# Performance work log

Hardware: AMD Instinct MI355X
Metric: run time of the kernel (lower is better)

The kernel has to match this reference:

```python
import math
import jax
import jax.numpy as jnp
from jax import lax
import numpy as np

D_MODEL = 1024
BATCH = 4
SEQ = 4096
DEPTH = 1

GRID_W = 64
CTX_LEN = 256
N_DIR = 2
DN_HEADS = 4
DN_HEAD_DIM = 128
DN_WIDTH = DN_HEADS * DN_HEAD_DIM
DN_CHUNK = 64
SHORT_CONV = 3
S5_WIDTH = 512
S5_GROUP = 16
S5_GROUPS = S5_WIDTH // S5_GROUP
S5_STATE = 64
D_FF = 2816
FFN_CONV = 3
N_BRANCH = 2
N_MOD = 6
RMS_EPS = 1e-6
L2_EPS = 1e-6
IN_SIZES = (DN_WIDTH, DN_WIDTH, DN_WIDTH, DN_WIDTH, N_DIR * DN_HEADS, N_DIR * DN_HEADS, S5_WIDTH, D_MODEL, D_MODEL)
IN_COLS = 4 * DN_WIDTH + 2 * N_DIR * DN_HEADS + S5_WIDTH + N_BRANCH * D_MODEL


def rmsnorm(x, w):
    xf = x.astype(jnp.float32)
    y = xf * lax.rsqrt(jnp.mean(xf * xf, axis=-1, keepdims=True) + RMS_EPS)
    return (y * w.astype(jnp.float32)).astype(x.dtype)


def l2norm(x):
    xf = x.astype(jnp.float32)
    return xf * lax.rsqrt(jnp.sum(xf * xf, axis=-1, keepdims=True) + L2_EPS)


def modulate(h, shift, scale):
    return h * (1 + scale) + shift


def flip_if(a, rev, axis):
    return jnp.flip(a, axis=axis) if rev else a


def dw_conv1d(x, w):
    k = w.shape[0]
    pad = k // 2
    t = x.shape[1]
    xp = jnp.pad(x, ((0, 0), (pad, pad), (0, 0)))
    out = xp[:, 0:t] * w[0]
    for j in range(1, k):
        out = out + xp[:, j:j + t] * w[j]
    return out


def dw_conv2d(x, w, rows):
    b, t, ch = x.shape
    img = x.reshape(b, rows, t // rows, ch)
    y = lax.conv_general_dilated(img, w[:, :, None, :].astype(x.dtype), (1, 1), 'SAME',
                                 dimension_numbers=('NHWC', 'HWIO', 'NHWC'), feature_group_count=ch)
    return y.reshape(b, t, ch)


def gated_delta_chunked(q, k, v, g, beta, s0):
    bsz, h, t, _ = q.shape
    dv = v.shape[-1]
    n = t // DN_CHUNK

    def chunks(a):
        return jnp.moveaxis(a.reshape(bsz, h, n, DN_CHUNK, *a.shape[3:]), 2, 0)

    q, k, v, beta = chunks(q), chunks(k), chunks(v), chunks(beta)
    g = jnp.cumsum(chunks(g), axis=-1)
    kb = k * beta[..., None]
    vb = v * beta[..., None]
    idx = jnp.arange(DN_CHUNK)
    incl = idx[:, None] >= idx[None, :]
    strict = idx[:, None] > idx[None, :]
    diff = g[..., :, None] - g[..., None, :]
    decay = jnp.where(incl, jnp.exp(jnp.where(incl, diff, 0.0)), 0.0)
    lmat = jnp.where(strict, jnp.einsum('nbhcd,nbhsd->nbhcs', kb, k) * decay, 0.0)
    rhs = jnp.concatenate([vb, kb * jnp.exp(g)[..., None]], axis=-1)
    sol = lax.linalg.triangular_solve(lmat, rhs, left_side=True, lower=True, unit_diagonal=True)
    u, w = sol[..., :dv], sol[..., dv:]
    a_intra = jnp.einsum('nbhcd,nbhsd->nbhcs', q, k) * decay

    def step(state, xs):
        q_i, k_i, u_i, w_i, g_i, a_i = xs
        v_new = u_i - jnp.einsum('bhck,bhkv->bhcv', w_i, state)
        o = (jnp.einsum('bhck,bhkv->bhcv', q_i * jnp.exp(g_i)[..., None], state)
             + jnp.einsum('bhcs,bhsv->bhcv', a_i, v_new))
        g_last = g_i[..., -1:]
        state = (state * jnp.exp(g_last)[..., None]
                 + jnp.einsum('bhck,bhcv->bhkv', k_i * jnp.exp(g_last - g_i)[..., None], v_new))
        return state, o

    s_fin, o = lax.scan(step, s0, (q, k, u, w, g, a_intra))
    o = jnp.moveaxis(o, 0, 2).reshape(bsz, h, t, dv)
    return s_fin, o


def delta_prep(q, k, v, beta_logit, alpha, conv_w, a_log, dt_bias):
    b, t, _ = q.shape
    qkv = jax.nn.silu(dw_conv1d(jnp.concatenate([q, k, v], axis=-1), conv_w))

    def heads(a):
        return a.reshape(b, t, DN_HEADS, DN_HEAD_DIM).transpose(0, 2, 1, 3)

    qh, kh, vh = [heads(a) for a in jnp.split(qkv, 3, axis=-1)]
    qh = l2norm(qh) * (DN_HEAD_DIM ** -0.5)
    kh = l2norm(kh)
    vh = vh.astype(jnp.float32)

    def per_dir(a):
        return a.astype(jnp.float32).reshape(b, t, N_DIR, DN_HEADS).transpose(0, 2, 3, 1)

    beta = jax.nn.sigmoid(per_dir(beta_logit))
    g = (-jnp.exp(a_log.astype(jnp.float32))[None, :, :, None]
         * jax.nn.softplus(per_dir(alpha) + dt_bias.astype(jnp.float32)[None, :, :, None]))
    return qh, kh, vh, g, beta


def delta_branch(p_ctx, p_lat, conv_w, a_log, dt_bias, norm_w, w_out, need_ctx):
    qc, kc, vc, zc, bc, ac = p_ctx
    ql, kl, vl, zl, bl, al = p_lat
    ctx_in = delta_prep(qc, kc, vc, bc, ac, conv_w, a_log, dt_bias)
    lat_in = delta_prep(ql, kl, vl, bl, al, conv_w, a_log, dt_bias)
    b = ql.shape[0]
    s0 = jnp.zeros((b, DN_HEADS, DN_HEAD_DIM, DN_HEAD_DIM), jnp.float32)
    o_ctx = jnp.zeros_like(ctx_in[2])
    o_lat = jnp.zeros_like(lat_in[2])
    for r in range(N_DIR):
        rev = r == 1
        qh, kh, vh, g, beta = ctx_in
        s_ctx, o = gated_delta_chunked(flip_if(qh, rev, 2), flip_if(kh, rev, 2), flip_if(vh, rev, 2),
                                       flip_if(g[:, r], rev, 2), flip_if(beta[:, r], rev, 2), s0)
        if need_ctx:
            o_ctx = o_ctx + flip_if(o, rev, 2)
        qh, kh, vh, g, beta = lat_in
        _, o = gated_delta_chunked(flip_if(qh, rev, 2), flip_if(kh, rev, 2), flip_if(vh, rev, 2),
                                   flip_if(g[:, r], rev, 2), flip_if(beta[:, r], rev, 2), s_ctx)
        o_lat = o_lat + flip_if(o, rev, 2)

    def post(o, z):
        t = o.shape[2]
        on = rmsnorm(o.transpose(0, 2, 1, 3), norm_w)
        zf = z.astype(jnp.float32).reshape(b, t, DN_HEADS, DN_HEAD_DIM)
        y = (on * jax.nn.silu(zf)).reshape(b, t, DN_WIDTH).astype(z.dtype)
        return y @ w_out

    out_lat = post(o_lat, zl)
    out_ctx = post(o_ctx, zc) if need_ctx else None
    return out_ctx, out_lat


def s5_discretize(a_re, a_im, log_step, b_re, b_im):
    lam = lax.complex(a_re.astype(jnp.float32), a_im.astype(jnp.float32))
    step = jnp.exp(log_step.astype(jnp.float32))[:, None]
    lam_bar = jnp.exp(lam * step)
    bmat = lax.complex(b_re.astype(jnp.float32), b_im.astype(jnp.float32))
    b_bar = ((lam_bar - 1.0) / lam)[..., None] * bmat
    return lam_bar, b_bar


def s5_combine(left, right):
    a_l, b_l = left
    a_r, b_r = right
    return a_r * a_l, a_r * b_l + b_r


def s5_scan(u, lam_bar, b_bar, x0):
    bu = lax.complex(jnp.einsum('btgp,gnp->btgn', u, jnp.real(b_bar)),
                     jnp.einsum('btgp,gnp->btgn', u, jnp.imag(b_bar)))
    bu = bu.at[:, 0].add(lam_bar * x0)
    lam_el = jnp.broadcast_to(lam_bar, bu.shape)
    _, xs = lax.associative_scan(s5_combine, (lam_el, bu), axis=1)
    return xs


def s5_readout(c_re, c_im, xs):
    return (jnp.einsum('gpn,btgn->btgp', c_re, jnp.real(xs))
            - jnp.einsum('gpn,btgn->btgp', c_im, jnp.imag(xs)))


def s5_branch(u_ctx, u_lat, a_re, a_im, log_step, b_re, b_im, c_re, c_im, d_skip,
              w_glu, b_glu, w_out, need_ctx):
    def groups(u):
        return u.astype(jnp.float32).reshape(u.shape[0], u.shape[1], S5_GROUPS, S5_GROUP)

    gc, gl = groups(u_ctx), groups(u_lat)
    dsk = d_skip.astype(jnp.float32).reshape(S5_GROUPS, S5_GROUP)
    y_ctx = dsk * gc
    y_lat = dsk * gl
    x0 = jnp.zeros((gl.shape[0], S5_GROUPS, S5_STATE), jnp.complex64)
    for r in range(N_DIR):
        rev = r == 1
        lam_bar, b_bar = s5_discretize(a_re[r], a_im[r], log_step[r], b_re[r], b_im[r])
        cr = c_re[r].astype(jnp.float32)
        ci = c_im[r].astype(jnp.float32)
        xs_ctx = s5_scan(flip_if(gc, rev, 1), lam_bar, b_bar, x0)
        xs_lat = s5_scan(flip_if(gl, rev, 1), lam_bar, b_bar, xs_ctx[:, -1])
        y_lat = y_lat + flip_if(s5_readout(cr, ci, xs_lat), rev, 1)
        if need_ctx:
            y_ctx = y_ctx + flip_if(s5_readout(cr, ci, xs_ctx), rev, 1)

    def glu_out(y, dtype):
        y = jax.nn.gelu(y.reshape(y.shape[0], y.shape[1], S5_WIDTH)).astype(dtype)
        z = y @ w_glu + b_glu
        y = z[..., :S5_WIDTH] * jax.nn.sigmoid(z[..., S5_WIDTH:])
        return y @ w_out

    out_lat = glu_out(y_lat, u_lat.dtype)
    out_ctx = glu_out(y_ctx, u_ctx.dtype) if need_ctx else None
    return out_ctx, out_lat


def conv_ffn(h, w_up, conv_w, w_down, rows):
    u = dw_conv2d(h @ w_up, conv_w, rows)
    gate, val = jnp.split(u, 2, axis=-1)
    return (jax.nn.silu(gate) * val) @ w_down


def setup_inputs(seed: int = 0) -> dict:
    key = jax.random.key(seed)
    ks = iter(list(jax.random.split(key, 48)))
    f32 = jnp.float32
    L = DEPTH

    def nrm(shape, scale):
        return jax.random.normal(next(ks), shape, f32) * scale

    def gain(shape):
        return 1.0 + nrm(shape, 0.02)

    x = nrm((BATCH, SEQ, D_MODEL), 1.0)
    c = nrm((BATCH, D_MODEL), 1.0)
    ctx = nrm((BATCH, CTX_LEN, D_MODEL), 1.0)
    c_ctx = nrm((D_MODEL,), 1.0)
    w_ada = nrm((L, D_MODEL, N_MOD * D_MODEL), 0.5 * D_MODEL ** -0.5)
    b_ada = nrm((L, N_MOD * D_MODEL), 0.02)
    norm1_w = gain((L, D_MODEL))
    w_in = nrm((L, D_MODEL, IN_COLS), D_MODEL ** -0.5)
    dn_conv_w = nrm((L, SHORT_CONV, 3 * DN_WIDTH), SHORT_CONV ** -0.5)
    dn_a_log = jnp.log(jax.random.uniform(next(ks), (L, N_DIR, DN_HEADS), f32, 1.0, 16.0))
    dt = jnp.exp(jax.random.uniform(next(ks), (L, N_DIR, DN_HEADS), f32, math.log(1e-3), math.log(1e-1)))
    dn_dt_bias = dt + jnp.log(-jnp.expm1(-dt))
    dn_norm_w = gain((L, DN_HEAD_DIM))
    w_a_out = nrm((L, DN_WIDTH, D_MODEL), DN_WIDTH ** -0.5)
    s5_a_re = -0.5 + nrm((L, N_DIR, S5_GROUPS, S5_STATE), 0.01)
    s5_a_im = jnp.pi * jnp.arange(S5_STATE, dtype=f32) + nrm((L, N_DIR, S5_GROUPS, S5_STATE), 0.01)
    s5_log_step = jax.random.uniform(next(ks), (L, N_DIR, S5_GROUPS), f32, math.log(1e-3), math.log(1e-1))
    s5_b_re = nrm((L, N_DIR, S5_GROUPS, S5_STATE, S5_GROUP), (2 * S5_GROUP) ** -0.5)
    s5_b_im = nrm((L, N_DIR, S5_GROUPS, S5_STATE, S5_GROUP), (2 * S5_GROUP) ** -0.5)
    s5_c_re = nrm((L, N_DIR, S5_GROUPS, S5_GROUP, S5_STATE), S5_STATE ** -0.5)
    s5_c_im = nrm((L, N_DIR, S5_GROUPS, S5_GROUP, S5_STATE), S5_STATE ** -0.5)
    s5_d = nrm((L, S5_WIDTH), 0.5)
    w_glu = nrm((L, S5_WIDTH, 2 * S5_WIDTH), S5_WIDTH ** -0.5)
# ... rest of the reference not shown
```

## Files before the change

### kernel.hip

```cpp
#include <hip/hip_runtime.h>
#include <hip/hip_cooperative_groups.h>
#include <cstdio>
#include <cstdint>
namespace cg = cooperative_groups;

#ifndef MULTI_LAUNCH
#define MULTI_LAUNCH 0
#endif

typedef unsigned short u16;
typedef __attribute__((ext_vector_type(8))) short bf16x8;
typedef __attribute__((ext_vector_type(4))) float f32x4;
typedef __attribute__((ext_vector_type(16))) float f32x16;

#define NT 512
constexpr int LDS_BYTES = 131072 + 1024;
constexpr int NPHASE = 18;

constexpr size_t OFF_WT_IN   = 0;
constexpr size_t OFF_WT_AOUT = 9699328;
constexpr size_t OFF_WT_GLU  = 10747904;
constexpr size_t OFF_WT_BOUT = 11796480;
constexpr size_t OFF_WT_O    = 12845056;
constexpr size_t OFF_WT_UP   = 14942208;
constexpr size_t OFF_WT_DOWN = 26476544;
constexpr size_t OFF_MOD     = 32243712;
constexpr size_t OFF_BAR     = 32505856;
constexpr size_t OFF_R2      = 33554432;
constexpr size_t OFF_R1      = 69206016;
constexpr size_t OFF_KTAB    = OFF_R1;
constexpr size_t OFF_MEND    = OFF_R1 + 2097152;
constexpr size_t OFF_MST     = OFF_R1 + 10485760;
constexpr size_t OFF_MINTRA  = OFF_R1 + 18874368;
constexpr size_t OFF_R3      = 104857600;
constexpr size_t OFF_O       = OFF_R3;
constexpr size_t OFF_XIN     = OFF_R3 + 33554432;
// ... 89 lines not shown
            __builtin_amdgcn_fence(__ATOMIC_ACQUIRE, "agent");
            asm volatile("s_waitcnt vmcnt(0)" ::: "memory");
        }
    }
    __syncthreads();
}


typedef __attribute__((ext_vector_type(2))) float f32x2_t;
typedef __attribute__((ext_vector_type(2))) __bf16 bf16x2_t;
__device__ __forceinline__ u16 f2bf(float f) {
  const __bf16 h = (__bf16)f;
  return __builtin_bit_cast(u16, h);
}
__device__ __forceinline__ float bf2f(u16 h) { return __uint_as_float(((uint32_t)h) << 16); }
__device__ __forceinline__ uint32_t pack2(float a, float b) {
  const f32x2_t v = {a, b};
  const bf16x2_t r = __builtin_convertvector(v, bf16x2_t);
  return __builtin_bit_cast(uint32_t, r);
}
__device__ __forceinline__ float lo16(uint32_t w) { return __uint_as_float(w << 16); }
__device__ __forceinline__ float hi16(uint32_t w) { return __uint_as_float(w & 0xffff0000u); }
__device__ __forceinline__ int opq(int v) { asm volatile("" : "+v"(v)); return v; }
__device__ __forceinline__ float sigm(float x) { return 1.f / (1.f + __expf(-x)); }
__device__ __forceinline__ void unpack8(uint4 v, float* f) {
  f[0] = lo16(v.x); f[1] = hi16(v.x); f[2] = lo16(v.y); f[3] = hi16(v.y);
  f[4] = lo16(v.z); f[5] = hi16(v.z); f[6] = lo16(v.w); f[7] = hi16(v.w);
}
__device__ __forceinline__ uint4 pack8(const float* f) {
  uint4 v; v.x = pack2(f[0], f[1]); v.y = pack2(f[2], f[3]); v.z = pack2(f[4], f[5]); v.w = pack2(f[6], f[7]);
  return v;
}
__device__ __forceinline__ float wsum64(float v) {
#pragma unroll
  for (int o = 32; o > 0; o >>= 1) v += __shfl_xor(v, o, 64);
  return v;
}
__device__ __forceinline__ float gelu_tanh(float x) {
  float u = 0.7978845608028654f * (x + 0.044715f * x * x * x);
  float t = 1.f - 2.f / (1.f + __expf(2.f * u));
  return 0.5f * x * (1.f + t);
}

__device__ __forceinline__ void g_frag(const u16* as, const u16* bs, int ks, bf16x8 (&a)[2], bf16x8 (&b)[2]) {
  a[0] = *(const bf16x8*)(as + ks * 16);
  a[1] = *(const bf16x8*)(as + 32 * 72 + ks * 16);
// ... 42 lines not shown
    *(uint4*)(bs_) = S##4;                                                   \
    *(uint4*)(bs_ + 64 * 72) = S##5;                                         \
  }
#define G_STEP(S, BUF, kt_)                                                               \
  {                                                                                       \
    const u16* as = As + ((BUF) * 256 + wm * 64 + fr) * 72 + fq * 8;                      \
    const u16* bs = Bs + ((BUF) * 128 + wn * 64 + fr) * 72 + fq * 8;                      \
    bf16x8 fa0[2], fb0[2], fa1[2], fb1[2], fa2[2], fb2[2];                                \
    g_frag(as, bs, 0, fa0, fb0);                                                          \
    g_frag(as, bs, 1, fa1, fb1);                                                          \
    __builtin_amdgcn_sched_barrier(0);                                                    \
    G_STORE(S, (BUF) ^ 1)                                                                 \
    G_LOAD(S, (kt_) + 4)                                                                  \
    __builtin_amdgcn_sched_barrier(0);                                                    \
    g_frag(as, bs, 2, fa2, fb2);                                                          \
    __builtin_amdgcn_sched_barrier(0);                                                    \
    g_mma(fa0, fb0, acc);                                                                 \
    __builtin_amdgcn_sched_barrier(0);                                                    \
    g_frag(as, bs, 3, fa0, fb0);                                                          \
    __builtin_amdgcn_sched_barrier(0);                                                    \
    g_mma(fa1, fb1, acc);                                                                 \
    g_mma(fa2, fb2, acc);                                                                 \
    g_mma(fa0, fb0, acc);                                                                 \
    __syncthreads();                                                                      \
  }
  G_LOAD(p, 0)
  __syncthreads();
  G_STORE(p, 0)
  G_LOAD(q, 1)
  G_LOAD(r, 2)
  G_LOAD(p, 3)
  __syncthreads();
  for (int kt = 0; kt < nk; kt += 6) {
    G_STEP(q, 0, kt)
    G_STEP(r, 1, kt + 1)
    if (kt + 2 < nk) {
      G_STEP(p, 0, kt + 2)
      G_STEP(q, 1, kt + 3)
    }
    if (kt + 4 < nk) {
      G_STEP(r, 0, kt + 4)
      G_STEP(p, 1, kt + 5)
    }
  }
#undef G_STEP
#undef G_LOAD
#undef G_STORE
}

__device__ __forceinline__ void acc_zero(f32x16 (&acc)[2][2]) {
#pragma unroll
  for (int i = 0; i < 2; ++i)
#pragma unroll
    for (int j = 0; j < 2; ++j)
#pragma unroll
// ... 14 lines not shown
      if (r < 2048) return r;
      if (r < 2560) return 2064 + (r - 2048);
      if (r < 2576) return 2048 + (r - 2560);
      if (r < 2688) return -1;
      if (r < 3712) return 2576 + (r - 2688);
      return 3600 + (r - 3712);
    case 2: {
      int tile = r >> 7, wn = (r >> 6) & 1, wi = r & 63;
      return (wi < 32) ? (tile * 64 + wn * 32 + wi) : (512 + tile * 64 + wn * 32 + (wi - 32));
    }
    case 5: {
      int hh = r / 2816, cc = r % 2816;
      return (cc < 1408) ? (hh * 1408 + cc) : (2816 + hh * 1408 + (cc - 1408));
    }
    default: return r;
  }
}

__device__ __forceinline__ void convert_item(const float* __restrict__ src, int K, int N, u16* __restrict__ dst, int which, int item, char* lds) {
  float* tile = (float*)lds;
  const int tid = opq(threadIdx.x);
  const int kb = K >> 8;
  const int r0 = (item / kb) * 64, k0 = (item % kb) * 256;
  __syncthreads();
  {
    const int n4 = (tid & 15) * 4, kk = tid >> 4;
    const int sc = srccol(which, r0 + n4);
    float4 v[8];
#pragma unroll
    for (int it = 0; it < 8; ++it) {
      const int k = kk + 32 * it;
      v[it] = (sc >= 0) ? *(const float4*)(src + (size_t)(k0 + k) * N + sc) : make_float4(0.f, 0.f, 0.f, 0.f);
    }
#pragma unroll
    for (int it = 0; it < 8; ++it) {
      const int k = kk + 32 * it;
      tile[(n4 + 0) * 257 + k] = v[it].x; tile[(n4 + 1) * 257 + k] = v[it].y;
      tile[(n4 + 2) * 257 + k] = v[it].z; tile[(n4 + 3) * 257 + k] = v[it].w;
    }
  }
  __syncthreads();
  {
    const int ks = (tid & 31) * 8, rr = tid >> 5;
#pragma unroll
    for (int it = 0; it < 4; ++it) {
      const int row = rr + 16 * it;
      float f[8];
#pragma unroll
      for (int e = 0; e < 8; ++e) f[e] = tile[row * 257 + ks + e];
      *(uint4*)(dst + (size_t)(r0 + row) * K + k0 + ks) = pack8(f);
    }
  }
}

__device__ __forceinline__ void mod_item(const Params& P, int item, char* lds) {
  float* sc = (float*)lds;
  float* red = sc + 5 * 1024;
  const int tid = opq(threadIdx.x);
  __syncthreads();
  for (int i = tid; i < 5 * 1024; i += NT) {
    const int r = i >> 10, k = i & 1023;
    float v = (r < 4) ? P.c[r * 1024 + k] : P.c_ctx[k];
    sc[i] = v * sigm(v);
  }
  __syncthreads();
  const int nn = tid & 31, kg = tid >> 5;
  const int n = item * 32 + nn;
  float a0 = 0, a1 = 0, a2 = 0, a3 = 0, a4 = 0;
  for (int kk = 0; kk < 64; ++kk) {
    const int k = kg * 64 + kk;
    const float wv = P.w_ada[(size_t)k * 6144 + n];
    a0 += sc[k] * wv; a1 += sc[1024 + k] * wv; a2 += sc[2048 + k] * wv; a3 += sc[3072 + k] * wv; a4 += sc[4096 + k] * wv;
  }
  red[(kg * 5 + 0) * 32 + nn] = a0; red[(kg * 5 + 1) * 32 + nn] = a1; red[(kg * 5 + 2) * 32 + nn] = a2;
  red[(kg * 5 + 3) * 32 + nn] = a3; red[(kg * 5 + 4) * 32 + nn] = a4;
  __syncthreads();
  if (tid < 160) {
    const int r = tid >> 5, n2 = tid & 31;
    float s = 0.f;
#pragma unroll
    for (int g = 0; g < 16; ++g) s += red[(g * 5 + r) * 32 + n2];
    float* MOD = (float*)(P.ws + OFF_MOD);
    MOD[r * 6144 + item * 32 + n2] = s + P.b_ada[item * 32 + n2];
  }
}

__device__ __forceinline__ void lam_pow(float step, float are, float aim, int e, float& pr, float& pi) {
  const float mag = expf((float)e * step * are);
  double ang = (double)e * (double)step * (double)aim;
  ang -= 6.283185307179586476925 * rint(ang * 0.15915494309189533577);
  float s, c;
  __sincosf((float)ang, &s, &c);
  pr = mag * c; pi = mag * s;
}

__device__ __forceinline__ void s5tab_item(const Params& P, int item, char* lds) {
  const int tid = opq(threadIdx.x);
  const int tau = item & 31, g = (item >> 5) & 31, r = item >> 10;
  float* cfr = (float*)lds;
  float* cfi = cfr + 64;
  float* p0r = cfi + 64;
  float* p0i = p0r + 64;
  float* p1r = p0i + 64;
  float* p1i = p1r + 64;
  float* Gr = p1i + 64;
  float* Gi = Gr + 1024;
  float* Cr = Gi + 1024;
  float* Ci = Cr + 1024;
  const int rg = r * 32 + g;
  __syncthreads();
  if (tid < 64) {
    const int n = tid;
    const float step = expf(P.s5_log_step[rg]);
    const float are = P.s5_a_re[rg * 64 + n], aim = P.s5_a_im[rg * 64 + n];
    const float za = step * are;
    double zb = (double)step * (double)aim;
    zb -= 6.283185307179586476925 * rint(zb * 0.15915494309189533577);
    float sb, cb, sh, ch;
    __sincosf((float)zb, &sb, &cb);
    __sincosf((float)(0.5 * zb), &sh, &ch);
    const float em1 = expm1f(za);
    const float re1 = em1 * cb - 2.f * sh * sh;
    const float im1 = (1.f + em1) * sb;
    const float den = are * are + aim * aim;
    cfr[n] = (re1 * are + im1 * aim) / den;
    cfi[n] = (im1 * are - re1 * aim) / den;
    float pr, pi;
    lam_pow(step, are, aim, tau, pr, pi);
    p0r[n] = pr; p0i[n] = pi;
    lam_pow(step, are, aim, tau + 1, pr, pi);
    p1r[n] = pr; p1i[n] = pi;
  }
  for (int i = tid; i < 1024; i += NT) {
    Cr[i] = P.s5_c_re[(size_t)rg * 1024 + i];
    Ci[i] = P.s5_c_im[(size_t)rg * 1024 + i];
  }
  __syncthreads();
  for (int i = tid; i < 1024; i += NT) {
    const int n = i >> 4;
    const float br = P.s5_b_re[(size_t)rg * 1024 + i], bi = P.s5_b_im[(size_t)rg * 1024 + i];
    const float tr = cfr[n] * br - cfi[n] * bi, ti = cfr[n] * bi + cfi[n] * br;
    Gr[i] = p0r[n] * tr - p0i[n] * ti;
    Gi[i] = p0r[n] * ti + p0i[n] * tr;
  }
  __syncthreads();
  u16* MEND = (u16*)(P.ws + OFF_MEND);
  u16* MST = (u16*)(P.ws + OFF_MST);
  float* KTAB = (float*)(P.ws + OFF_KTAB);
  {
    const int ii = (r == 0) ? (31 - tau) : tau;
    for (int i = tid; i < 2048; i += NT) {
      const int part = i >> 10, n = (i >> 4) & 63, pi_ = i & 15;
      const float v = part ? Gi[n * 16 + pi_] : Gr[n * 16 + pi_];
      MEND[((size_t)g * 256 + r * 128 + part * 64 + n) * 512 + ii * 16 + pi_] = f2bf(v);
    }
  }
  if (tid < 256) {
    const int po = tid >> 4, pi_ = tid & 15;
    float s = 0.f;
    for (int n = 0; n < 64; ++n) s += Cr[po * 64 + n] * Gr[n * 16 + pi_] - Ci[po * 64 + n] * Gi[n * 16 + pi_];
    KTAB[(((size_t)rg) * 32 + tau) * 256 + tid] = s;
  }
  {
    const int jj = (r == 0) ? tau : (31 - tau);
    for (int i = tid; i < 2048; i += NT) {
      const int po = i >> 7, part = (i >> 6) & 1, n = i & 63;
      const float cr = Cr[po * 64 + n], ci = Ci[po * 64 + n];
      const float v = part ? -(cr * p1i[n] + ci * p1r[n]) : (cr * p1r[n] - ci * p1i[n]);
// ... 806 lines not shown
#pragma unroll
    for (int p = 0; p < 64; ++p) Wg[p * 128] = f2bf(-sol[p]);
  }
}

__device__ __forceinline__ void delta_prep_item(const Params& P, int item, char* lds) {
  const int tid = opq(threadIdx.x), lane = tid & 63, wv = tid >> 6, fr = lane & 15, fq = lane >> 4;
  const int cid = item >> 2, h = item & 3;
  const int row0 = cid * 64;
  int seq_lo, seq_hi;
  if (cid < 256) { seq_lo = (cid >> 6) * 4096; seq_hi = seq_lo + 4096; }
  else { seq_lo = 16384 + ((cid - 256) >> 2) * 256; seq_hi = seq_lo + 256; }
  u16* Qs = (u16*)(lds + opq(0));
  u16* Ks = (u16*)(lds + opq(17408));
  u16* Vs = (u16*)(lds + opq(34816));
  float* KKs = (float*)(lds + opq(52224));
  float* QKs = (float*)(lds + opq(69632));
  float* Lt = (float*)(lds + opq(87040));
  float* gtok = (float*)(lds + opq(119808));
  float* btok = gtok + 128;
  float* gcp = btok + 128;
  float* bpp = gcp + 128;
  u16* QKN = (u16*)((char*)P.out + OFF_QKN);
  __syncthreads();
  {
    const int j = tid >> 3, sg = tid & 7;
    const int row = row0 + j;
    const bool hm = (row - 1 >= seq_lo), hp = (row + 1 < seq_hi);
    const u16* qkv = (const u16*)(P.ws + OFF_R3);
#pragma unroll
    for (int s = 0; s < 3; ++s) {
      const int col = s * 512 + h * 128 + sg * 16;
      const u16* p0 = qkv + (size_t)row * 1536 + col;
      float y[16];
      float ssq = 0.f;
#pragma unroll
      for (int hh = 0; hh < 2; ++hh) {
        const uint4 c0 = *(const uint4*)(p0 + hh * 8);
        uint4 m0 = *(const uint4*)(p0 - (hm ? 1536 : 0) + hh * 8);
        uint4 n0 = *(const uint4*)(p0 + (hp ? 1536 : 0) + hh * 8);
        m0.x = hm ? m0.x : 0u; m0.y = hm ? m0.y : 0u; m0.z = hm ? m0.z : 0u; m0.w = hm ? m0.w : 0u;
        n0.x = hp ? n0.x : 0u; n0.y = hp ? n0.y : 0u; n0.z = hp ? n0.z : 0u; n0.w = hp ? n0.w : 0u;
        float fc[8], fm[8], fn[8];
        unpack8(c0, fc); unpack8(m0, fm); unpack8(n0, fn);
        const float* cwp = P.dn_conv_w + col + hh * 8;
        float cw0[8], cw1[8], cw2[8];
        {
// ... 16 lines not shown
        ssq += __shfl_xor(ssq, 1, 64); ssq += __shfl_xor(ssq, 2, 64); ssq += __shfl_xor(ssq, 4, 64);
        const float sc = rsqrtf(ssq + 1e-6f) * ((s == 0) ? 0.08838834764831845f : 1.f);
#pragma unroll
        for (int e = 0; e < 16; ++e) y[e] *= sc;
      }
      u16* dl = ((s == 0) ? Qs : ((s == 1) ? Ks : Vs)) + j * 136 + sg * 16;
      const uint4 o0 = pack8(y), o1 = pack8(y + 8);
      *(uint4*)dl = o0; *(uint4*)(dl + 8) = o1;
      if (s < 2) {
        u16* dg = QKN + (size_t)row * 1024 + s * 512 + h * 128 + sg * 16;
        *(uint4*)dg = o0; *(uint4*)(dg + 8) = o1;
      }
    }
  }
  if (tid < 128) {
    const int j = tid & 63, dir = tid >> 6;
    const float* BA = (const float*)(P.ws + OFF_BA) + (size_t)(row0 + j) * 16;
    const float bl = BA[dir * 4 + h], al = BA[8 + dir * 4 + h];
    const float xx = al + P.dn_dt_bias[dir * 4 + h];
    const float sp = (xx > 20.f) ? xx : log1pf(expf(xx));
    gtok[dir * 64 + j] = -expf(P.dn_a_log[dir * 4 + h]) * sp;
    btok[dir * 64 + j] = 1.f / (1.f + expf(-bl));
  }
  __syncthreads();
  if (tid < 128) {
    const int dir = tid >> 6, p = tid & 63;
    const int tk = dir ? (63 - p) : p;
    float a = gtok[dir * 64 + tk];
    const float bv = btok[dir * 64 + tk];
#pragma unroll
    for (int o = 1; o < 64; o <<= 1) {
      const float t = __shfl_up(a, o, 64);
      if (p >= o) a += t;
    }
    gcp[dir * 64 + p] = a;
    bpp[dir * 64 + p] = bv;
  }
  {
#pragma unroll
    for (int q = 0; q < 4; ++q) {
      const int t = wv * 4 + q;
      const int which = t >> 4, mi = (t >> 2) & 3, ni = t & 3;
      const u16* Am = (which ? Qs : Ks) + (mi * 16 + fr) * 136 + fq * 8;
      const u16* Bm = Ks + (ni * 16 + fr) * 136 + fq * 8;
      f32x4 a4 = {0.f, 0.f, 0.f, 0.f};
#pragma unroll
      for (int kk = 0; kk < 4; ++kk)
        a4 = __builtin_amdgcn_mfma_f32_16x16x32_bf16(*(const bf16x8*)(Am + kk * 32), *(const bf16x8*)(Bm + kk * 32), a4, 0, 0, 0);
      float* dst = which ? QKs : KKs;
#pragma unroll
      for (int e = 0; e < 4; ++e) dst[(mi * 16 + fq * 4 + e) * 68 + ni * 16 + fr] = a4[e];
    }
  }
  __syncthreads();
  const int itb = item * 2;
  {
    u16* AQ = (u16*)((char*)P.out + OFF_AQ);
#pragma unroll 8
    for (int idx = tid; idx < 8192; idx += NT) {
      const int dir = idx >> 12, p = (idx >> 6) & 63, s = idx & 63;
      const int tp = dir ? (63 - p) : p, ts = dir ? (63 - s) : s;
      const float dg = gcp[dir * 64 + p] - gcp[dir * 64 + s];
      const float dec = (p >= s) ? __expf(dg) : 0.f;
      AQ[((size_t)(itb + dir) * 64 + p) * 64 + s] = f2bf(QKs[tp * 68 + ts] * dec);
    }
#pragma unroll 8
    for (int idx = tid; idx < 8192; idx += NT) {
      const int dir = idx >> 12, s = (idx >> 6) & 63, p = idx & 63;
      const int tp = dir ? (63 - p) : p, ts = dir ? (63 - s) : s;
      const float dg = gcp[dir * 64 + p] - gcp[dir * 64 + s];
      const float lv = (p > s) ? bpp[dir * 64 + p] * KKs[ts * 68 + tp] * __expf(dg) : 0.f;
      Lt[dir * 4096 + s * 64 + p] = lv;
    }
    if (tid < 128) {
      float* GC = (float*)(P.ws + OFF_GC);
      GC[(size_t)(itb + (tid >> 6)) * 64 + (tid & 63)] = gcp[tid];
    }
  }
  __syncthreads();
  if (tid < 256) solve_cols<0>(P, itb, tid, Lt, bpp, gcp, Vs, Ks);
  else solve_cols<1>(P, itb, tid - 256, Lt, bpp, gcp, Vs, Ks);
}

__device__ __forceinline__ void s5end_tile(const Params& P, int t, char* lds) {
  const int g = t / 6, mt = (t % 6) >> 1, nt = t & 1;
  const int m0 = mt * 256, n0 = nt * 128;
  f32x16 acc[2][2];
  acc_zero(acc);
  gemm_main((const u16*)(P.ws + OFF_U5) + ((size_t)g * 544 + m0) * 512, 512,
            (const u16*)(P.ws + OFF_MEND) + ((size_t)g * 256 + n0) * 512, 512, 512, acc, (u16*)lds);
  TILE_COORDS
  float* E = (float*)(P.ws + OFF_E);
#pragma unroll
  for (int i = 0; i < 2; ++i)
#pragma unroll
    for (int j = 0; j < 2; ++j)
#pragma unroll
      for (int e = 0; e < 16; ++e) {
        const int row = TROW(m0, i, e);
        if (row < 544) E[((size_t)g * 544 + row) * 256 + TCOL(n0, j)] = acc[i][j][e];
      }
}
// ... 8 lines not shown
      a1[kk] = *(const bf16x8*)(Wl + (wq * 16 + fr) * 136 + kk * 32 + fq * 8);
      a2[kk] = *(const bf16x8*)(QTl + (wq * 16 + fr) * 136 + kk * 32 + fq * 8);
    }
    __builtin_amdgcn_sched_barrier(0);
#pragma unroll
    for (int kk = 0; kk < 4; ++kk) {
      av = __builtin_amdgcn_mfma_f32_16x16x32_bf16(a1[kk], bS[kk], av, 0, 0, 0);
      ao = __builtin_amdgcn_mfma_f32_16x16x32_bf16(a2[kk], bS[kk], ao, 0, 0, 0);
    }
  }
  {
    uint2 v; v.x = pack2(av[0], av[1]); v.y = pack2(av[2], av[3]);
    *(uint2*)(VT + (wd * 16 + fr) * 72 + wq * 16 + fq * 4) = v;
  }
  bf16x8 qa[2], k0[2], k1[2];
#pragma unroll
  for (int ks = 0; ks < 2; ++ks) {
    qa[ks] = *(const bf16x8*)(AQl + (wq * 16 + fr) * 72 + ks * 32 + fq * 8);
    k0[ks] = *(const bf16x8*)(KTl + ((2 * wq) * 16 + fr) * 72 + ks * 32 + fq * 8);
    k1[ks] = *(const bf16x8*)(KTl + ((2 * wq + 1) * 16 + fr) * 72 + ks * 32 + fq * 8);
  }
  accS0[0] *= gl; accS0[1] *= gl; accS0[2] *= gl; accS0[3] *= gl;
  accS1[0] *= gl; accS1[1] *= gl; accS1[2] *= gl; accS1[3] *= gl;
  __syncthreads();
  {
    bf16x8 bV[2];
#pragma unroll
    for (int ks = 0; ks < 2; ++ks) bV[ks] = *(const bf16x8*)(VT + (wd * 16 + fr) * 72 + ks * 32 + fq * 8);
#pragma unroll
    for (int ks = 0; ks < 2; ++ks) {
      ao = __builtin_amdgcn_mfma_f32_16x16x32_bf16(qa[ks], bV[ks], ao, 0, 0, 0);
      accS0 = __builtin_amdgcn_mfma_f32_16x16x32_bf16(k0[ks], bV[ks], accS0, 0, 0, 0);
      accS1 = __builtin_amdgcn_mfma_f32_16x16x32_bf16(k1[ks], bV[ks], accS1, 0, 0, 0);
    }
  }
  {
    uint2 v; v.x = pack2(accS0[0], accS0[1]); v.y = pack2(accS0[2], accS0[3]);
    *(uint2*)(ST + (wd * 16 + fr) * 136 + (2 * wq) * 16 + fq * 4) = v;
    v.x = pack2(accS1[0], accS1[1]); v.y = pack2(accS1[2], accS1[3]);
    *(uint2*)(ST + (wd * 16 + fr) * 136 + (2 * wq + 1) * 16 + fq * 4) = v;
  }
}

__device__ __forceinline__ void delta_scan_block(const Params& P, int sb, char* lds) {
  const int tid = opq(threadIdx.x), lane = tid & 63, w = tid >> 6, fr = lane & 15, fq = lane >> 4;
  const int bhd = sb & 31, dvq = sb >> 5;
  const int b = bhd >> 3, h = (bhd >> 1) & 3, dir = bhd & 1;
  const int wd = w & 1, wq = w >> 1;
  const int dv0 = dvq * 32 + wd * 16;
  u16* Wl = (u16*)(lds + opq(0));
  u16* QTl = (u16*)(lds + opq(17408));
  u16* KTl = (u16*)(lds + opq(34816));
  u16* AQl = (u16*)(lds + opq(53248));
  u16* ST = (u16*)(lds + opq(62464));
  u16* VT = (u16*)(lds + opq(71168));
  __syncthreads();
  for (int i = tid; i < 32 * 136 / 2; i += NT) ((uint32_t*)ST)[i] = 0u;
  f32x4 accS0 = {0.f, 0.f, 0.f, 0.f}, accS1 = {0.f, 0.f, 0.f, 0.f};
  const u16* QKN = (const u16*)((const char*)P.out + OFF_QKN);
  const u16* AQg = (const u16*)((const char*)P.out + OFF_AQ);
  const u16* Wg = (const u16*)(P.ws + OFF_R2);
  const u16* UFg = (const u16*)(P.ws + OFF_UF);
  const float* GC = (const float*)(P.ws + OFF_GC);
  u16* Og = (u16*)(P.ws + OFF_O);

#define SC_DECL(S)                                                   \
  uint4 S##w0, S##w1, S##q0, S##q1, S##k0, S##k1, S##a;              \
  float S##gq0, S##gq1, S##gk, S##g63;                               \
  uint2 S##u;                                                        \
  int S##row0 = 0, S##lat = 0;
#define SC_PF_ONE(S, i)                                                                            \
    {                                                                                              \
      const int id = tid + (i) * 512;                                                              \
      const int p = id >> 4, seg = id & 15;                                                        \
      const int tk = dir ? (63 - p) : p;                                                           \
      S##w##i = *(const uint4*)(Wg + it2__ * 8192 + p * 128 + seg * 8);                            \
      S##q##i = *(const uint4*)(QKN + (size_t)(S##row0 + tk) * 1024 + h * 128 + seg * 8);          \
      S##gq##i = GC[it2__ * 64 + p];                                                               \
      const int s = id & 63, sg2 = id >> 6;                                                        \
      const int tks = dir ? (63 - s) : s;                                                          \
      S##k##i = *(const uint4*)(QKN + (size_t)(S##row0 + tks) * 1024 + 512 + h * 128 + sg2 * 8);   \
    }
#define SC_PREFETCH(S, n_)                                                                         \
  {                                                                                                \
    const int n__ = (n_);                                                                          \
    int cid__;                                                                                     \
    if (n__ < 4) { cid__ = 256 + b * 4 + (dir ? (3 - n__) : n__); S##lat = 0; }                    \
    else { const int m__ = n__ - 4; cid__ = b * 64 + (dir ? (63 - m__) : m__); S##lat = 1; }       \
    S##row0 = cid__ * 64;                                                                          \
    const size_t it2__ = (size_t)((cid__ * 4 + h) * 2 + dir);                                      \
    SC_PF_ONE(S, 0)                                                                                \
    SC_PF_ONE(S, 1)                                                                                \
    S##gk = GC[it2__ * 64 + (tid & 63)];                                                           \
    S##g63 = GC[it2__ * 64 + 63];                                                                  \
    S##a = *(const uint4*)(AQg + it2__ * 4096 + (tid >> 3) * 64 + (tid & 7) * 8);                  \
    S##u = *(const uint2*)(UFg + (it2__ * 128 + dv0 + fr) * 64 + wq * 16 + fq * 4);                \
  }
#define SC_STAGE_ONE(S, i)                                                    \
    {                                                                         \
      const int id = tid + (i) * 512;                                         \
      const int p = id >> 4, seg = id & 15;                                   \
      *(uint4*)(Wl + p * 136 + seg * 8) = S##w##i;                            \
      float f[8];                                                             \
      unpack8(S##q##i, f);                                                    \
      const float sq = __expf(S##gq##i);                                      \
      f[0] *= sq; f[1] *= sq; f[2] *= sq; f[3] *= sq; f[4] *= sq; f[5] *= sq; f[6] *= sq; f[7] *= sq; \
      *(uint4*)(QTl + p * 136 + seg * 8) = pack8(f);                          \
      const int s = id & 63, sg2 = id >> 6;                                   \
      unpack8(S##k##i, f);                                                    \
      u16* kd = KTl + (sg2 * 8) * 72 + s;                                     \
      kd[0 * 72] = f2bf(f[0] * sk); kd[1 * 72] = f2bf(f[1] * sk); kd[2 * 72] = f2bf(f[2] * sk); kd[3 * 72] = f2bf(f[3] * sk); \
      kd[4 * 72] = f2bf(f[4] * sk); kd[5 * 72] = f2bf(f[5] * sk); kd[6 * 72] = f2bf(f[6] * sk); kd[7 * 72] = f2bf(f[7] * sk); \
    }
#define SC_STEP(S, n_)                                                                                \
  {                                                                                                   \
    const int cur_row0 = S##row0, cur_lat = S##lat;                                                   \
    const float gl = __expf(S##g63);                                                                  \
    const float sk = __expf(S##g63 - S##gk);                                                          \
    SC_STAGE_ONE(S, 0)                                                                                \
    SC_STAGE_ONE(S, 1)                                                                                \
    *(uint4*)(AQl + (tid >> 3) * 72 + (tid & 7) * 8) = S##a;                                          \
    f32x4 av = f32x4{lo16(S##u.x), hi16(S##u.x), lo16(S##u.y), hi16(S##u.y)};                         \
    f32x4 ao = f32x4{0.f, 0.f, 0.f, 0.f};                                                             \
    __syncthreads();                                                                                  \
    if ((n_) + 2 < 68) SC_PREFETCH(S, (n_) + 2)                                                       \
    scan_chunk(Wl, QTl, KTl, AQl, ST, VT, wd, wq, fr, fq, gl, av, ao, accS0, accS1);                  \
    if (cur_lat) {                                                                                    \
      _Pragma("unroll") for (int e = 0; e < 4; ++e) {                                                 \
        const int p = wq * 16 + fq * 4 + e;                                                           \
        const int tk = dir ? (63 - p) : p;                                                            \
        Og[((size_t)dir * 16384 + cur_row0 + tk) * 512 + h * 128 + dv0 + fr] = f2bf(ao[e]);           \
      }                                                                                               \
    }                                                                                                 \
    __syncthreads();                                                                                  \
  }
  SC_DECL(A)
  SC_DECL(B)
  SC_PREFETCH(A, 0)
  SC_PREFETCH(B, 1)
  for (int n = 0; n < 68; n += 2) {
    SC_STEP(A, n)
    SC_STEP(B, n + 1)
  }
#undef SC_DECL
#undef SC_PF_ONE
#undef SC_PREFETCH
#undef SC_STAGE_ONE
#undef SC_STEP
}

__device__ __forceinline__ void s5_carry_block(const Params& P, int cb) {
  const int idx = cb * NT + opq(threadIdx.x);
  const int n = idx & 63, g = (idx >> 6) & 31, r = (idx >> 11) & 1, b = idx >> 12;
  const int rg = r * 32 + g;
  const float step = expf(P.s5_log_step[rg]);
  float lr, li;
  lam_pow(step, P.s5_a_re[rg * 64 + n], P.s5_a_im[rg * 64 + n], 32, lr, li);
  const float* E = (const float*)(P.ws + OFF_E) + (size_t)g * 544 * 256 + r * 128 + n;
  u16* XIN = (u16*)(P.ws + OFF_XIN) + (size_t)g * 512 * 256 + r * 128 + n;
  float xr = 0.f, xi = 0.f;
  for (int k = 0; k < 8; ++k) {
    const int cc = r ? (7 - k) : k;
    const int row = 512 + b * 8 + cc;
    const float er = E[(size_t)row * 256], ei = E[(size_t)row * 256 + 64];
    const float nr = lr * xr - li * xi + er, ni = lr * xi + li * xr + ei;
    xr = nr; xi = ni;
  }
  for (int k = 0; k < 128; ++k) {
    const int cc = r ? (127 - k) : k;
    const int row = b * 128 + cc;
    XIN[(size_t)row * 256] = f2bf(xr);
    XIN[(size_t)row * 256 + 64] = f2bf(xi);
    const float er = E[(size_t)row * 256], ei = E[(size_t)row * 256 + 64];
    const float nr = lr * xr - li * xi + er, ni = lr * xi + li * xr + ei;
    xr = nr; xi = ni;
  }
}

__device__ __forceinline__ void s5out_tile(const Params& P, int t, char* lds) {
  const int g = t >> 3, mt = (t >> 2) & 1, nt = t & 3;
  const int m0 = mt * 256, n0 = nt * 128;
  f32x16 acc[2][2];
  acc_zero(acc);
  gemm_main((const u16*)(P.ws + OFF_XIN) + ((size_t)g * 512 + m0) * 256, 256,
            (const u16*)(P.ws + OFF_MST) + ((size_t)g * 512 + n0) * 256, 256, 256, acc, (u16*)lds);
  gemm_main((const u16*)(P.ws + OFF_U5) + ((size_t)g * 544 + m0) * 512, 512,
            (const u16*)(P.ws + OFF_MINTRA) + ((size_t)g * 512 + n0) * 512, 512, 512, acc, (u16*)lds);
  TILE_COORDS
  u16* YB = (u16*)(P.ws + OFF_YB);
#pragma unroll
  for (int i = 0; i < 2; ++i)
#pragma unroll
    for (int j = 0; j < 2; ++j)
#pragma unroll
      for (int e = 0; e < 16; ++e) {
        const int row = TROW(m0, i, e), nn = TCOL(n0, j);
        const int token = row * 32 + (nn >> 4);
        YB[(size_t)token * 512 + g * 16 + (nn & 15)] = f2bf(gelu_tanh(acc[i][j][e]));
// ... 441 lines not shown
```

Baseline: 1.620 ms.

## Use LDS-only barriers, explicit vmcnt prefetch waits, and batch S5 carry loads

Replaces __syncthreads with a barrier that waits only on LDS counters. Global loads can now stay in flight across barriers in the GEMM pipeline and the DeltaNet scan. The scan prefetch uses inline-asm global loads with explicit s_waitcnt vmcnt so the next chunk's loads overlap the current chunk's compute. The S5 carry loop also batches eight E loads ahead of its serial recurrence to hide memory latency. In exchange, correctness now relies on hand-managed memory counters, so a wrong count or reordering risks races.

```diff
diff --git a/kernel.hip b/kernel.hip
--- a/kernel.hip
+++ b/kernel.hip
@@ -12,6 +12,8 @@
 typedef __attribute__((ext_vector_type(8))) short bf16x8;
 typedef __attribute__((ext_vector_type(4))) float f32x4;
 typedef __attribute__((ext_vector_type(16))) float f32x16;
+typedef __attribute__((ext_vector_type(4))) unsigned int u32x4;
+typedef __attribute__((ext_vector_type(2))) unsigned int u32x2;
 
 #define NT 512
 constexpr int LDS_BYTES = 131072 + 1024;
@@ -147,6 +149,11 @@
 __device__ __forceinline__ float lo16(uint32_t w) { return __uint_as_float(w << 16); }
 __device__ __forceinline__ float hi16(uint32_t w) { return __uint_as_float(w & 0xffff0000u); }
 __device__ __forceinline__ int opq(int v) { asm volatile("" : "+v"(v)); return v; }
+__device__ __forceinline__ void lds_barrier() {
+  asm volatile("s_waitcnt lgkmcnt(0)" ::: "memory");
+  __builtin_amdgcn_s_barrier();
+  asm volatile("" ::: "memory");
+}
 __device__ __forceinline__ float sigm(float x) { return 1.f / (1.f + __expf(-x)); }
 __device__ __forceinline__ void unpack8(uint4 v, float* f) {
   f[0] = lo16(v.x); f[1] = hi16(v.x); f[2] = lo16(v.y); f[3] = hi16(v.y);
@@ -235,15 +242,15 @@
     g_mma(fa1, fb1, acc);                                                                 \
     g_mma(fa2, fb2, acc);                                                                 \
     g_mma(fa0, fb0, acc);                                                                 \
-    __syncthreads();                                                                      \
+    lds_barrier();                                                                      \
   }
   G_LOAD(p, 0)
-  __syncthreads();
+  lds_barrier();
   G_STORE(p, 0)
   G_LOAD(q, 1)
   G_LOAD(r, 2)
   G_LOAD(p, 3)
-  __syncthreads();
+  lds_barrier();
   for (int kt = 0; kt < nk; kt += 6) {
     G_STEP(q, 0, kt)
     G_STEP(r, 1, kt + 1)
@@ -304,7 +311,7 @@
   const int tid = opq(threadIdx.x);
   const int kb = K >> 8;
   const int r0 = (item / kb) * 64, k0 = (item % kb) * 256;
-  __syncthreads();
+  lds_barrier();
   {
     const int n4 = (tid & 15) * 4, kk = tid >> 4;
     const int sc = srccol(which, r0 + n4);
@@ -321,7 +328,7 @@
       tile[(n4 + 2) * 257 + k] = v[it].z; tile[(n4 + 3) * 257 + k] = v[it].w;
     }
   }
-  __syncthreads();
+  lds_barrier();
   {
     const int ks = (tid & 31) * 8, rr = tid >> 5;
 #pragma unroll
@@ -339,13 +346,13 @@
   float* sc = (float*)lds;
   float* red = sc + 5 * 1024;
   const int tid = opq(threadIdx.x);
-  __syncthreads();
+  lds_barrier();
   for (int i = tid; i < 5 * 1024; i += NT) {
     const int r = i >> 10, k = i & 1023;
     float v = (r < 4) ? P.c[r * 1024 + k] : P.c_ctx[k];
     sc[i] = v * sigm(v);
   }
-  __syncthreads();
+  lds_barrier();
   const int nn = tid & 31, kg = tid >> 5;
   const int n = item * 32 + nn;
   float a0 = 0, a1 = 0, a2 = 0, a3 = 0, a4 = 0;
@@ -356,7 +363,7 @@
   }
   red[(kg * 5 + 0) * 32 + nn] = a0; red[(kg * 5 + 1) * 32 + nn] = a1; red[(kg * 5 + 2) * 32 + nn] = a2;
   red[(kg * 5 + 3) * 32 + nn] = a3; red[(kg * 5 + 4) * 32 + nn] = a4;
-  __syncthreads();
+  lds_barrier();
   if (tid < 160) {
     const int r = tid >> 5, n2 = tid & 31;
     float s = 0.f;
@@ -390,7 +397,7 @@
   float* Cr = Gi + 1024;
   float* Ci = Cr + 1024;
   const int rg = r * 32 + g;
-  __syncthreads();
+  lds_barrier();
   if (tid < 64) {
     const int n = tid;
     const float step = expf(P.s5_log_step[rg]);
@@ -417,7 +424,7 @@
     Cr[i] = P.s5_c_re[(size_t)rg * 1024 + i];
     Ci[i] = P.s5_c_im[(size_t)rg * 1024 + i];
   }
-  __syncthreads();
+  lds_barrier();
   for (int i = tid; i < 1024; i += NT) {
     const int n = i >> 4;
     const float br = P.s5_b_re[(size_t)rg * 1024 + i], bi = P.s5_b_im[(size_t)rg * 1024 + i];
@@ -425,7 +432,7 @@
     Gr[i] = p0r[n] * tr - p0i[n] * ti;
     Gi[i] = p0r[n] * ti + p0i[n] * tr;
   }
-  __syncthreads();
+  lds_barrier();
   u16* MEND = (u16*)(P.ws + OFF_MEND);
   u16* MST = (u16*)(P.ws + OFF_MST);
   float* KTAB = (float*)(P.ws + OFF_KTAB);
@@ -1278,7 +1285,7 @@
   float* gcp = btok + 128;
   float* bpp = gcp + 128;
   u16* QKN = (u16*)((char*)P.out + OFF_QKN);
-  __syncthreads();
+  lds_barrier();
   {
     const int j = tid >> 3, sg = tid & 7;
     const int row = row0 + j;
@@ -1341,7 +1348,7 @@
     gtok[dir * 64 + j] = -expf(P.dn_a_log[dir * 4 + h]) * sp;
     btok[dir * 64 + j] = 1.f / (1.f + expf(-bl));
   }
-  __syncthreads();
+  lds_barrier();
   if (tid < 128) {
     const int dir = tid >> 6, p = tid & 63;
     const int tk = dir ? (63 - p) : p;
@@ -1371,7 +1378,7 @@
       for (int e = 0; e < 4; ++e) dst[(mi * 16 + fq * 4 + e) * 68 + ni * 16 + fr] = a4[e];
     }
   }
-  __syncthreads();
+  lds_barrier();
   const int itb = item * 2;
   {
     u16* AQ = (u16*)((char*)P.out + OFF_AQ);
@@ -1396,7 +1403,7 @@
       GC[(size_t)(itb + (tid >> 6)) * 64 + (tid & 63)] = gcp[tid];
     }
   }
-  __syncthreads();
+  lds_barrier();
   if (tid < 256) solve_cols<0>(P, itb, tid, Lt, bpp, gcp, Vs, Ks);
   else solve_cols<1>(P, itb, tid - 256, Lt, bpp, gcp, Vs, Ks);
 }
@@ -1451,7 +1458,7 @@
   }
   accS0[0] *= gl; accS0[1] *= gl; accS0[2] *= gl; accS0[3] *= gl;
   accS1[0] *= gl; accS1[1] *= gl; accS1[2] *= gl; accS1[3] *= gl;
-  __syncthreads();
+  lds_barrier();
   {
     bf16x8 bV[2];
 #pragma unroll
@@ -1483,7 +1490,7 @@
   u16* AQl = (u16*)(lds + opq(53248));
   u16* ST = (u16*)(lds + opq(62464));
   u16* VT = (u16*)(lds + opq(71168));
-  __syncthreads();
+  lds_barrier();
   for (int i = tid; i < 32 * 136 / 2; i += NT) ((uint32_t*)ST)[i] = 0u;
   f32x4 accS0 = {0.f, 0.f, 0.f, 0.f}, accS1 = {0.f, 0.f, 0.f, 0.f};
   const u16* QKN = (const u16*)((const char*)P.out + OFF_QKN);
@@ -1493,22 +1500,25 @@
   const float* GC = (const float*)(P.ws + OFF_GC);
   u16* Og = (u16*)(P.ws + OFF_O);
 
+#define GLD16(dst, ptr) asm volatile("global_load_dwordx4 %0, %1, off" : "=v"(dst) : "v"(ptr) : "memory")
+#define GLD8(dst, ptr) asm volatile("global_load_dwordx2 %0, %1, off" : "=v"(dst) : "v"(ptr) : "memory")
+#define GLD4(dst, ptr) asm volatile("global_load_dword %0, %1, off" : "=v"(dst) : "v"(ptr) : "memory")
 #define SC_DECL(S)                                                   \
-  uint4 S##w0, S##w1, S##q0, S##q1, S##k0, S##k1, S##a;              \
+  u32x4 S##w0, S##w1, S##q0, S##q1, S##k0, S##k1, S##a;              \
   float S##gq0, S##gq1, S##gk, S##g63;                               \
-  uint2 S##u;                                                        \
+  u32x2 S##u;                                                        \
   int S##row0 = 0, S##lat = 0;
 #define SC_PF_ONE(S, i)                                                                            \
     {                                                                                              \
       const int id = tid + (i) * 512;                                                              \
       const int p = id >> 4, seg = id & 15;                                                        \
       const int tk = dir ? (63 - p) : p;                                                           \
-      S##w##i = *(const uint4*)(Wg + it2__ * 8192 + p * 128 + seg * 8);                            \
-      S##q##i = *(const uint4*)(QKN + (size_t)(S##row0 + tk) * 1024 + h * 128 + seg * 8);          \
-      S##gq##i = GC[it2__ * 64 + p];                                                               \
+      GLD16(S##w##i, Wg + it2__ * 8192 + p * 128 + seg * 8);                                       \
+      GLD16(S##q##i, QKN + (size_t)(S##row0 + tk) * 1024 + h * 128 + seg * 8);                     \
+      GLD4(S##gq##i, GC + it2__ * 64 + p);                                                         \
       const int s = id & 63, sg2 = id >> 6;                                                        \
       const int tks = dir ? (63 - s) : s;                                                          \
-      S##k##i = *(const uint4*)(QKN + (size_t)(S##row0 + tks) * 1024 + 512 + h * 128 + sg2 * 8);   \
+      GLD16(S##k##i, QKN + (size_t)(S##row0 + tks) * 1024 + 512 + h * 128 + sg2 * 8);              \
     }
 #define SC_PREFETCH(S, n_)                                                                         \
   {                                                                                                \
@@ -1520,62 +1530,75 @@
     const size_t it2__ = (size_t)((cid__ * 4 + h) * 2 + dir);                                      \
     SC_PF_ONE(S, 0)                                                                                \
     SC_PF_ONE(S, 1)                                                                                \
-    S##gk = GC[it2__ * 64 + (tid & 63)];                                                           \
-    S##g63 = GC[it2__ * 64 + 63];                                                                  \
-    S##a = *(const uint4*)(AQg + it2__ * 4096 + (tid >> 3) * 64 + (tid & 7) * 8);                  \
-    S##u = *(const uint2*)(UFg + (it2__ * 128 + dv0 + fr) * 64 + wq * 16 + fq * 4);                \
-  }
+    GLD4(S##gk, GC + it2__ * 64 + (tid & 63));                                                     \
+    GLD4(S##g63, GC + it2__ * 64 + 63);                                                            \
+    GLD16(S##a, AQg + it2__ * 4096 + (tid >> 3) * 64 + (tid & 7) * 8);                             \
+    GLD8(S##u, UFg + (it2__ * 128 + dv0 + fr) * 64 + wq * 16 + fq * 4);                            \
+  }
+#define SC_WAIT(S, CNT)                                                                            \
+  asm volatile("s_waitcnt vmcnt(" #CNT ")"                                                         \
+               : "+v"(S##w0), "+v"(S##w1), "+v"(S##q0), "+v"(S##q1), "+v"(S##k0), "+v"(S##k1), "+v"(S##a), \
+                 "+v"(S##gq0), "+v"(S##gq1), "+v"(S##gk), "+v"(S##g63), "+v"(S##u)                 \
+               :: "memory");
 #define SC_STAGE_ONE(S, i)                                                    \
     {                                                                         \
       const int id = tid + (i) * 512;                                         \
       const int p = id >> 4, seg = id & 15;                                   \
-      *(uint4*)(Wl + p * 136 + seg * 8) = S##w##i;                            \
+      *(u32x4*)(Wl + p * 136 + seg * 8) = S##w##i;                            \
       float f[8];                                                             \
-      unpack8(S##q##i, f);                                                    \
+      unpack8(make_uint4(S##q##i.x, S##q##i.y, S##q##i.z, S##q##i.w), f);     \
       const float sq = __expf(S##gq##i);                                      \
       f[0] *= sq; f[1] *= sq; f[2] *= sq; f[3] *= sq; f[4] *= sq; f[5] *= sq; f[6] *= sq; f[7] *= sq; \
       *(uint4*)(QTl + p * 136 + seg * 8) = pack8(f);                          \
       const int s = id & 63, sg2 = id >> 6;                                   \
-      unpack8(S##k##i, f);                                                    \
+      unpack8(make_uint4(S##k##i.x, S##k##i.y, S##k##i.z, S##k##i.w), f);     \
       u16* kd = KTl + (sg2 * 8) * 72 + s;                                     \
       kd[0 * 72] = f2bf(f[0] * sk); kd[1 * 72] = f2bf(f[1] * sk); kd[2 * 72] = f2bf(f[2] * sk); kd[3 * 72] = f2bf(f[3] * sk); \
       kd[4 * 72] = f2bf(f[4] * sk); kd[5 * 72] = f2bf(f[5] * sk); kd[6 * 72] = f2bf(f[6] * sk); kd[7 * 72] = f2bf(f[7] * sk); \
     }
-#define SC_STEP(S, n_)                                                                                \
+#define SC_STEP(S, n_, WCNT, DO_PF)                                                                   \
   {                                                                                                   \
+    SC_WAIT(S, WCNT)                                                                                  \
     const int cur_row0 = S##row0, cur_lat = S##lat;                                                   \
     const float gl = __expf(S##g63);                                                                  \
     const float sk = __expf(S##g63 - S##gk);                                                          \
     SC_STAGE_ONE(S, 0)                                                                                \
     SC_STAGE_ONE(S, 1)                                                                                \
-    *(uint4*)(AQl + (tid >> 3) * 72 + (tid & 7) * 8) = S##a;                                          \
+    *(u32x4*)(AQl + (tid >> 3) * 72 + (tid & 7) * 8) = S##a;                                          \
     f32x4 av = f32x4{lo16(S##u.x), hi16(S##u.x), lo16(S##u.y), hi16(S##u.y)};                         \
     f32x4 ao = f32x4{0.f, 0.f, 0.f, 0.f};                                                             \
-    __syncthreads();                                                                                  \
-    if ((n_) + 2 < 68) SC_PREFETCH(S, (n_) + 2)                                                       \
+    lds_barrier();                                                                                    \
+    if (DO_PF) SC_PREFETCH(S, (n_) + 2)                                                               \
     scan_chunk(Wl, QTl, KTl, AQl, ST, VT, wd, wq, fr, fq, gl, av, ao, accS0, accS1);                  \
     if (cur_lat) {                                                                                    \
-      _Pragma("unroll") for (int e = 0; e < 4; ++e) {                                                 \
-        const int p = wq * 16 + fq * 4 + e;                                                           \
-        const int tk = dir ? (63 - p) : p;                                                            \
-        Og[((size_t)dir * 16384 + cur_row0 + tk) * 512 + h * 128 + dv0 + fr] = f2bf(ao[e]);           \
-      }                                                                                               \
+      const int p0 = wq * 16 + fq * 4;                                                                \
+      u16* og = Og + ((size_t)dir * 16384 + cur_row0) * 512 + h * 128 + dv0 + fr;                     \
+      og[(size_t)(dir ? (63 - (p0 + 0)) : (p0 + 0)) * 512] = f2bf(ao[0]);                             \
+      og[(size_t)(dir ? (63 - (p0 + 1)) : (p0 + 1)) * 512] = f2bf(ao[1]);                             \
+      og[(size_t)(dir ? (63 - (p0 + 2)) : (p0 + 2)) * 512] = f2bf(ao[2]);                             \
+      og[(size_t)(dir ? (63 - (p0 + 3)) : (p0 + 3)) * 512] = f2bf(ao[3]);                             \
     }                                                                                                 \
-    __syncthreads();                                                                                  \
+    lds_barrier();                                                                                    \
   }
   SC_DECL(A)
   SC_DECL(B)
   SC_PREFETCH(A, 0)
   SC_PREFETCH(B, 1)
-  for (int n = 0; n < 68; n += 2) {
-    SC_STEP(A, n)
-    SC_STEP(B, n + 1)
-  }
+  for (int n = 0; n < 66; n += 2) {
+    SC_STEP(A, n, 12, true)
+    SC_STEP(B, n + 1, 12, true)
+  }
+  SC_STEP(A, 66, 0, false)
+  SC_STEP(B, 67, 0, false)
 #undef SC_DECL
 #undef SC_PF_ONE
 #undef SC_PREFETCH
+#undef SC_WAIT
 #undef SC_STAGE_ONE
 #undef SC_STEP
+#undef GLD16
+#undef GLD8
+#undef GLD4
 }
 
 __device__ __forceinline__ void s5_carry_block(const Params& P, int cb) {
@@ -1585,24 +1608,37 @@
   const float step = expf(P.s5_log_step[rg]);
   float lr, li;
   lam_pow(step, P.s5_a_re[rg * 64 + n], P.s5_a_im[rg * 64 + n], 32, lr, li);
-  const float* E = (const float*)(P.ws + OFF_E) + (size_t)g * 544 * 256 + r * 128 + n;
-  u16* XIN = (u16*)(P.ws + OFF_XIN) + (size_t)g * 512 * 256 + r * 128 + n;
+  const float* __restrict__ E = (const float*)(P.ws + OFF_E) + (size_t)g * 544 * 256 + r * 128 + n;
+  u16* __restrict__ XIN = (u16*)(P.ws + OFF_XIN) + (size_t)g * 512 * 256 + r * 128 + n;
   float xr = 0.f, xi = 0.f;
-  for (int k = 0; k < 8; ++k) {
-    const int cc = r ? (7 - k) : k;
-    const int row = 512 + b * 8 + cc;
-    const float er = E[(size_t)row * 256], ei = E[(size_t)row * 256 + 64];
-    const float nr = lr * xr - li * xi + er, ni = lr * xi + li * xr + ei;
-    xr = nr; xi = ni;
-  }
-  for (int k = 0; k < 128; ++k) {
-    const int cc = r ? (127 - k) : k;
-    const int row = b * 128 + cc;
-    XIN[(size_t)row * 256] = f2bf(xr);
-    XIN[(size_t)row * 256 + 64] = f2bf(xi);
-    const float er = E[(size_t)row * 256], ei = E[(size_t)row * 256 + 64];
-    const float nr = lr * xr - li * xi + er, ni = lr * xi + li * xr + ei;
-    xr = nr; xi = ni;
+  {
+    float er[8], ei[8];
+#pragma unroll
+    for (int k = 0; k < 8; ++k) {
+      const int row = 512 + b * 8 + (r ? (7 - k) : k);
+      er[k] = E[(size_t)row * 256]; ei[k] = E[(size_t)row * 256 + 64];
+    }
+#pragma unroll
+    for (int k = 0; k < 8; ++k) {
+      const float nr = lr * xr - li * xi + er[k], ni = lr * xi + li * xr + ei[k];
+      xr = nr; xi = ni;
+    }
+  }
+  for (int k0 = 0; k0 < 128; k0 += 8) {
+    float er[8], ei[8];
+#pragma unroll
+    for (int k = 0; k < 8; ++k) {
+      const int row = b * 128 + (r ? (127 - (k0 + k)) : (k0 + k));
+      er[k] = E[(size_t)row * 256]; ei[k] = E[(size_t)row * 256 + 64];
+    }
+#pragma unroll
+    for (int k = 0; k < 8; ++k) {
+      const int row = b * 128 + (r ? (127 - (k0 + k)) : (k0 + k));
+      XIN[(size_t)row * 256] = f2bf(xr);
+      XIN[(size_t)row * 256 + 64] = f2bf(xi);
+      const float nr = lr * xr - li * xi + er[k], ni = lr * xi + li * xr + ei[k];
+      xr = nr; xi = ni;
+    }
   }
 }
 
```

Measured after the change: 1.610 ms. Within noise of the previous version (-0.6%).
